# Kernel tuning notes

Hardware: AMD Instinct MI355X
Metric: run time of the kernel (lower is better)

## Reference

```python
import jax, jax.numpy as jnp
from jax import lax

D_MODEL = 1024
BATCH = 32
SEQ = 256
DEPTH = 2
DEC_BATCH = 2
DEC_SEQ = 2048
PAST_LEN = 512

GRID_W = 64
EPS = 1e-6
N_BRANCH = 3
D_RNN = 1024
LRU_HEADS = 8
LRU_BLOCK = D_RNN // LRU_HEADS
LRU_CONV_W = 4
LRU_C = 8.0
N_HEADS = 8
N_KV_HEADS = 2
KV_GROUPS = N_HEADS // N_KV_HEADS
HEAD_DIM = 128
D_ATTN = N_HEADS * HEAD_DIM
D_KV = N_KV_HEADS * HEAD_DIM
WINDOW = 128
BLOCK_Q = 128
ROPE_BASE = 10000.0
NEG_INF = -1e30
D_POOL = 1024
POOL_WINDOWS = (2, 4, 8, 16)
POOL_GROUP = D_POOL // len(POOL_WINDOWS)
D_IN = D_RNN + D_ATTN + 2 * D_KV + D_POOL + N_BRANCH * D_MODEL
D_FF = 2816
FFN_CONV_W = 3


def rmsnorm(x, g):
    xf = x.astype(jnp.float32)
    xf = xf * lax.rsqrt(jnp.mean(xf * xf, axis=-1, keepdims=True) + EPS)
    return xf.astype(x.dtype) * g


def dwconv(x, w, b, pad_left):
    T = x.shape[1]
    width = w.shape[0]
    xp = jnp.pad(x, ((0, 0), (pad_left, width - 1 - pad_left), (0, 0)))
    y = xp[:, 0:T] * w[0]
    for k in range(1, width):
        y = y + xp[:, k:k + T] * w[k]
    return y + b


def linear_scan(a, b, h0):
    b = b.at[:, 0].add(a[:, 0] * h0)

    def combine(left, right):
        a_l, b_l = left
        a_r, b_r = right
        return a_l * a_r, a_r * b_l + b_r

    _, h = lax.associative_scan(combine, (a, b), axis=1)
    return h


def rglru_direction(x, wa, ba, wx, bx, lam, h0):
    B, T, _ = x.shape
    xb = x.reshape(B, T, LRU_HEADS, LRU_BLOCK)
    r = jax.nn.sigmoid(jnp.einsum('bthi,hij->bthj', xb, wa).reshape(B, T, D_RNN) + ba)
    i = jax.nn.sigmoid(jnp.einsum('bthi,hij->bthj', xb, wx).reshape(B, T, D_RNN) + bx)
    log_a = -LRU_C * r * jax.nn.softplus(-lam)
    a = jnp.exp(log_a)
    b = jnp.sqrt(-jnp.expm1(2.0 * log_a)) * (i * x)
    return linear_scan(a, b, h0)


def rglru_bidir(x, p, h0):
    xf = x.astype(jnp.float32)
    h0 = h0.astype(jnp.float32)
    hf = rglru_direction(xf, p['lru_wa'][0], p['lru_ba'][0], p['lru_wx'][0], p['lru_bx'][0],
                         p['lru_lambda'][0], h0[:, 0])
    hb = jnp.flip(rglru_direction(jnp.flip(xf, 1), p['lru_wa'][1], p['lru_ba'][1], p['lru_wx'][1],
                                  p['lru_bx'][1], p['lru_lambda'][1], h0[:, 1]), 1)
    final = jnp.stack([hf[:, -1], hb[:, 0]], axis=1)
    return (hf + hb).astype(x.dtype), final.astype(x.dtype)


def rope_half(x, pos):
    nf = x.shape[-1] // 2
    freqs = ROPE_BASE ** (-jnp.arange(nf, dtype=jnp.float32) / nf)
    ang = pos.astype(jnp.float32)[:, None] * freqs[None, :]
    cos = jnp.cos(ang)[None, :, None, :]
    sin = jnp.sin(ang)[None, :, None, :]
    xf = x.astype(jnp.float32)
    x1, x2 = xf[..., :nf], xf[..., nf:]
    return jnp.concatenate([x1 * cos - x2 * sin, x1 * sin + x2 * cos], axis=-1)


def axial_rope(x):
    T = x.shape[1]
    rows = T // GRID_W
    row, col = jnp.meshgrid(jnp.arange(rows), jnp.arange(GRID_W), indexing='ij')
    half = x.shape[-1] // 2
    out = jnp.concatenate([rope_half(x[..., :half], row.reshape(-1)),
                           rope_half(x[..., half:], col.reshape(-1))], axis=-1)
    return out.astype(x.dtype)


def sink_logits(sink, B):
    return jnp.broadcast_to(sink.astype(jnp.float32).reshape(1, N_KV_HEADS, KV_GROUPS, 1, 1),
                            (B, N_KV_HEADS, KV_GROUPS, BLOCK_Q, 1))


def attn_context(q, k, v, sink):
    B, S = q.shape[:2]
    scale = HEAD_DIM ** -0.5
    sink_b = sink_logits(sink, B)

    def block(j):
        qj = lax.dynamic_slice_in_dim(q, j * BLOCK_Q, BLOCK_Q, axis=1)
        qj = qj.reshape(B, BLOCK_Q, N_KV_HEADS, KV_GROUPS, HEAD_DIM)
        s = jnp.einsum('bqkgd,bckd->bkgqc', qj, k).astype(jnp.float32) * scale
        pr = jax.nn.softmax(jnp.concatenate([s, sink_b], axis=-1), axis=-1)[..., :S]
        o = jnp.einsum('bkgqc,bckd->bqkgd', pr.astype(v.dtype), v)
        return o.reshape(B, BLOCK_Q, D_ATTN)

    out = lax.map(block, jnp.arange(S // BLOCK_Q))
    return jnp.transpose(out, (1, 0, 2, 3)).reshape(B, S, D_ATTN)


def attn_latent(q, k, v, kc, vc, sink):
    B, T = q.shape[:2]
    Lc = kc.shape[1]
    span = BLOCK_Q + 2 * WINDOW
    scale = HEAD_DIM ** -0.5
    kp = jnp.pad(k, ((0, 0), (WINDOW, WINDOW), (0, 0), (0, 0)))
    vp = jnp.pad(v, ((0, 0), (WINDOW, WINDOW), (0, 0), (0, 0)))
    sink_b = sink_logits(sink, B)

    def block(j):
        start = j * BLOCK_Q
        qj = lax.dynamic_slice_in_dim(q, start, BLOCK_Q, axis=1)
        qj = qj.reshape(B, BLOCK_Q, N_KV_HEADS, KV_GROUPS, HEAD_DIM)
        kj = lax.dynamic_slice_in_dim(kp, start, span, axis=1)
        vj = lax.dynamic_slice_in_dim(vp, start, span, axis=1)
        qpos = start + jnp.arange(BLOCK_Q)
        kpos = start - WINDOW + jnp.arange(span)
        valid = ((jnp.abs(qpos[:, None] - kpos[None, :]) <= WINDOW)
                 & (kpos >= 0)[None, :] & (kpos < T)[None, :])
        s_w = jnp.einsum('bqkgd,bwkd->bkgqw', qj, kj).astype(jnp.float32) * scale
        s_w = jnp.where(valid, s_w, NEG_INF)
        s_c = jnp.einsum('bqkgd,bckd->bkgqc', qj, kc).astype(jnp.float32) * scale
        pr = jax.nn.softmax(jnp.concatenate([s_w, s_c, sink_b], axis=-1), axis=-1)
        o = (jnp.einsum('bkgqw,bwkd->bqkgd', pr[..., :span].astype(vj.dtype), vj)
             + jnp.einsum('bkgqc,bckd->bqkgd', pr[..., span:span + Lc].astype(vc.dtype), vc))
        return o.reshape(B, BLOCK_Q, D_ATTN)

    out = lax.map(block, jnp.arange(T // BLOCK_Q))
    return jnp.transpose(out, (1, 0, 2, 3)).reshape(B, T, D_ATTN)


def multiscale_pool(x, w, scale):
    B, T, _ = x.shape
    xf = x.astype(jnp.float32)
    csum = jnp.concatenate([jnp.zeros((B, 1, D_POOL), jnp.float32), jnp.cumsum(xf, axis=1)], axis=1)
    t = jnp.arange(T)
    parts = []
    for gi, win in enumerate(POOL_WINDOWS):
        c0, c1 = gi * POOL_GROUP, (gi + 1) * POOL_GROUP
        lo = jnp.clip(t - win // 2, 0, T)
        hi = jnp.clip(t + win // 2, 0, T)
        cnt = (hi - lo).astype(jnp.float32)[None, :, None]
        mean = (csum[:, hi, c0:c1] - csum[:, lo, c0:c1]) / cnt
        parts.append(mean - xf[..., c0:c1])
    pooled = jnp.stack(parts, axis=2).astype(x.dtype)
    y = jnp.einsum('btgi,gij->btgj', pooled, w).reshape(B, T, D_POOL)
    return y * scale


def trunk_layer(x, mod, p, ctx_k, ctx_v, ctx_h):
    latent = ctx_k is not None
    B, T, _ = x.shape
    shift1, scale1, gate1, shift2, scale2, gate2 = jnp.split(mod, 6, axis=-1)
    h = rmsnorm(x, p['norm1']) * (1.0 + scale1) + shift1
    proj = h @ p['w_in']
    s0 = D_RNN
    s1 = s0 + D_ATTN
    s2 = s1 + D_KV
    s3 = s2 + D_KV
    s4 = s3 + D_POOL
    xa, q, k, v, xc, g = (proj[..., :s0], proj[..., s0:s1], proj[..., s1:s2],
                          proj[..., s2:s3], proj[..., s3:s4], proj[..., s4:])
    xa = dwconv(xa, p['lru_conv'], p['lru_conv_b'], LRU_CONV_W // 2)
    h0 = ctx_h if latent else jnp.zeros((B, 2, D_RNN), x.dtype)
    ya, h_final = rglru_bidir(xa, p, h0)
    q = q.reshape(B, T, N_HEADS, HEAD_DIM)
    k = k.reshape(B, T, N_KV_HEADS, HEAD_DIM)
    v = v.reshape(B, T, N_KV_HEADS, HEAD_DIM)
    if latent:
        yb = attn_latent(axial_rope(q), axial_rope(k), v, ctx_k, ctx_v, p['attn_sink'])
    else:
        yb = attn_context(q, k, v, p['attn_sink'])
    yc = multiscale_pool(xc, p['pool_w'], p['pool_scale'])
    gates = jax.nn.sigmoid(g + p['b_gate']).reshape(B, T, N_BRANCH, D_MODEL)
    merged = (gates[:, :, 0] * (ya @ p['w_branch'][0])
              + gates[:, :, 1] * (yb @ p['w_branch'][1])
              + gates[:, :, 2] * (yc @ p['w_branch'][2]))
    x = x + gate1 * (merged @ p['w_out'])
    h2 = rmsnorm(x, p['norm2']) * (1.0 + scale2) + shift2
    up = h2 @ p['ffn_up']
    gff = dwconv(up[..., :D_FF], p['ffn_conv'], p['ffn_conv_b'], FFN_CONV_W // 2)
    x = x + gate2 * ((jax.nn.gelu(gff) * up[..., D_FF:]) @ p['ffn_down'])
    return x, k, v, h_final


def setup_inputs(seed: int = 0) -> dict:
    key = jax.random.key(seed)
    ks = iter(jax.random.split(key, 32))

    def nrm(shape, s):
        return jax.random.normal(next(ks), shape, jnp.float32) * s

    u = jax.random.uniform(next(ks), (DEPTH, 2, D_RNN), jnp.float32, minval=0.9, maxval=0.999)
    a0 = u ** (1.0 / LRU_C)
    lru_lambda = jnp.log(a0) - jnp.log1p(-a0)
    return {
        'x_prompt': nrm((BATCH, SEQ, D_MODEL), 1.0),
        'x_sample': nrm((DEC_BATCH, DEC_SEQ, D_MODEL), 1.0),
        'cache_k': nrm((DEC_BATCH, DEPTH, PAST_LEN, N_KV_HEADS, HEAD_DIM), 1.0),
        'cache_v': nrm((DEC_BATCH, DEPTH, PAST_LEN, N_KV_HEADS, HEAD_DIM), 1.0),
        'state_lru': nrm((DEC_BATCH, DEPTH, 2, D_RNN), 0.5),
        'c': nrm((DEC_BATCH, D_MODEL), 1.0),
        'c_ctx': nrm((D_MODEL,), 1.0),
        'w_ada': nrm((DEPTH, D_MODEL, 6 * D_MODEL), 0.5 * D_MODEL ** -0.5),
        'b_ada': nrm((DEPTH, 6 * D_MODEL), 0.02),
        'norm1': 1.0 + nrm((DEPTH, D_MODEL), 0.05),
        'norm2': 1.0 + nrm((DEPTH, D_MODEL), 0.05),
        'w_in': nrm((DEPTH, D_MODEL, D_IN), D_MODEL ** -0.5),
        'b_gate': nrm((DEPTH, N_BRANCH * D_MODEL), 0.1),
        'lru_conv': nrm((DEPTH, LRU_CONV_W, D_RNN), LRU_CONV_W ** -0.5),
        'lru_conv_b': nrm((DEPTH, D_RNN), 0.02),
        'lru_wa': nrm((DEPTH, 2, LRU_HEADS, LRU_BLOCK, LRU_BLOCK), LRU_BLOCK ** -0.5),
        'lru_ba': nrm((DEPTH, 2, D_RNN), 0.1),
        'lru_wx': nrm((DEPTH, 2, LRU_HEADS, LRU_BLOCK, LRU_BLOCK), LRU_BLOCK ** -0.5),
        'lru_bx': nrm((DEPTH, 2, D_RNN), 0.1),
        'lru_lambda': lru_lambda,
        'attn_sink': nrm((DEPTH, N_HEADS), 0.5),
        'pool_w': nrm((DEPTH, len(POOL_WINDOWS), POOL_GROUP, POOL_GROUP), POOL_GROUP ** -0.5),
        'pool_scale': 1.0 + nrm((DEPTH, D_POOL), 0.05),
        'w_branch': nrm((DEPTH, N_BRANCH, D_MODEL, D_MODEL), D_MODEL ** -0.5),
        'w_out': nrm((DEPTH, D_MODEL, D_MODEL), D_MODEL ** -0.5),
        'ffn_up': nrm((DEPTH, D_MODEL, 2 * D_FF), D_MODEL ** -0.5),
        'ffn_conv': nrm((DEPTH, FFN_CONV_W, D_FF), FFN_CONV_W ** -0.5),
        'ffn_conv_b': nrm((DEPTH, D_FF), 0.02),
        'ffn_down': nrm((DEPTH, D_FF, D_MODEL), D_FF ** -0.5),
        'final_norm': 1.0 + nrm((D_MODEL,), 0.05),
    }


def reference(x_prompt, x_sample, cache_k, cache_v, state_lru, c, c_ctx, w_ada, b_ada, norm1, norm2,
              w_in, b_gate, lru_conv, lru_conv_b, lru_wa, lru_ba, lru_wx, lru_bx, lru_lambda, attn_sink,
# ... rest of the reference not shown
```

## Files before the change

kernel.hip:

```cpp
#include <hip/hip_runtime.h>
#include <hip/hip_cooperative_groups.h>
#include <cstdio>
namespace cg = cooperative_groups;

#define LAS __attribute__((address_space(3)))
typedef unsigned short bf16_t;
typedef short bf16x8 __attribute__((ext_vector_type(8)));
typedef float f32x4 __attribute__((ext_vector_type(4)));
typedef unsigned u32x4 __attribute__((ext_vector_type(4)));
typedef unsigned u32x2 __attribute__((ext_vector_type(2)));
typedef short bf16x4 __attribute__((ext_vector_type(4)));

constexpr int MROWS = 12288, MCTX = 8192;
constexpr size_t S24 = (size_t)MROWS * 1024 * 2;
constexpr size_t OFF_WIN = 0;
constexpr size_t OFF_WBR = OFF_WIN + (size_t)6656 * 1024 * 2;
constexpr size_t OFF_WOUT = OFF_WBR + (size_t)3 * 1024 * 1024 * 2;
constexpr size_t OFF_WUP = OFF_WOUT + (size_t)1024 * 1024 * 2;
constexpr size_t OFF_WDN = OFF_WUP + (size_t)5632 * 1024 * 2;
constexpr size_t OFF_GW = OFF_WDN + (size_t)1024 * 2816 * 2;
constexpr size_t OFF_PW = OFF_GW + (size_t)2 * 8 * 256 * 128 * 2;
constexpr size_t OFF_MOD = OFF_PW + (size_t)4 * 256 * 256 * 2;
constexpr size_t OFF_CK = OFF_MOD + (size_t)2 * 3 * 6144 * 4;
constexpr size_t OFF_CV = OFF_CK + (size_t)2 * 2 * 512 * 256 * 2;
constexpr size_t OFF_ROPE = OFF_CV + (size_t)2 * 2 * 512 * 256 * 2;
constexpr size_t OFF_SUMM = OFF_ROPE + (size_t)2 * 64 * 32 * 4;
constexpr size_t OFF_BAR = OFF_SUMM + (size_t)2 * 2 * 16 * 1024 * 2 * 4;
constexpr size_t OFF_ACT0 = OFF_BAR + 16384;
constexpr size_t OFF_XAQ = OFF_ACT0;
constexpr size_t OFF_XC = OFF_XAQ + 2 * S24;
constexpr size_t OFF_KB = OFF_XC + S24;
constexpr size_t OFF_VB = OFF_KB + (size_t)MROWS * 256 * 2;
constexpr size_t OFF_GT = OFF_VB + (size_t)MROWS * 256 * 2;
constexpr size_t OFF_YB = OFF_GT + S24;
constexpr size_t OFF_PL = OFF_YB + S24;
constexpr size_t OFF_YA = OFF_PL + S24;
constexpr size_t OFF_H = OFF_YA + S24;
constexpr size_t OFF_END = OFF_H + S24;
constexpr size_t OFF_ACT = OFF_XAQ;
constexpr size_t OFF_SU = OFF_END;
constexpr size_t OFF_SV = OFF_SU + (size_t)192 * 4 * 2816 * 2;
constexpr size_t OFF_END2 = OFF_SV + (size_t)192 * 2 * 2816 * 2;
constexpr size_t OUT_K = (size_t)MROWS * 1024;
constexpr size_t OUT_V = OUT_K + (size_t)32 * 2 * 256 * 256;
constexpr size_t OUT_H = OUT_V + (size_t)32 * 2 * 256 * 256;

struct Params {
    const float *x_prompt, *x_sample, *cache_k, *cache_v, *state_lru, *c, *c_ctx, *w_ada, *b_ada, *norm1, *norm2,
        *w_in, *b_gate, *lru_conv, *lru_conv_b, *lru_wa, *lru_ba, *lru_wx, *lru_bx, *lru_lambda, *attn_sink,
        *pool_w, *pool_scale, *w_branch, *w_out, *ffn_up, *ffn_conv, *ffn_conv_b, *ffn_down, *final_norm;
    float* out; unsigned char* ws;
};

typedef float f32x2_ __attribute__((ext_vector_type(2)));
typedef __bf16 bf16x2_ __attribute__((ext_vector_type(2)));
__device__ __forceinline__ unsigned pack2(float a, float b) { const f32x2_ v = {a, b}; const bf16x2_ r = __builtin_convertvector(v, bf16x2_); return __builtin_bit_cast(unsigned, r); }
__device__ __forceinline__ unsigned short f2bf(float f) { return (unsigned short)(pack2(f, f) & 0xffffu); }
__device__ __forceinline__ float bf2f(unsigned short b) { return __uint_as_float(((unsigned)b) << 16); }
__device__ __forceinline__ int otid() { int t = threadIdx.x; asm volatile("" : "+v"(t)); return t; }
__device__ __forceinline__ float sigmoidf_(float x) { return __builtin_amdgcn_rcpf(1.0f + __expf(-x)); }

constexpr int HTB = 128 * 64 * 2;
__device__ __forceinline__ int lds_byte(int r, int c) { const int st = (r >> 4) * 2 + (c >> 5), rr = r & 15, cc = c & 31, ob = rr * 64 + cc * 2; return st * 1024 + (ob ^ (((ob >> 9) & 1) << 5)); }
__device__ __forceinline__ void stage_rc(int b, int& R, int& C) { const int st = b / 1024, sb = b % 1024, swz = sb ^ (((sb >> 9) & 1) << 5); R = (st >> 1) * 16 + swz / 64; C = (st & 1) * 32 + (swz % 64) / 2; }

struct Unit { const char* a; const char* b; int pm, pn, z, row0, m192; };
struct Sched {
    const char* A; const char* B; int lda, ldb, acol, nM, nN, G, c, tm;
    __device__ __forceinline__ bool next(int i, Unit& u) const {
        const long L = (long)i * G + c; const int nwg = nM * nN; if (L >= nwg) return false;
        int wgid = (int)L; { const int q = nwg / 8, r = nwg % 8, xcd = wgid % 8, off = wgid / 8; wgid = (xcd < r ? xcd * (q + 1) : r * (q + 1) + (xcd - r) * q) + off; }
        const int nig = 8 * nN, gid = wgid / nig, fm = gid * 8, gsz = (nM - fm) < 8 ? (nM - fm) : 8;
        u.pm = fm + ((wgid % nig) % gsz); u.pn = (wgid % nig) / gsz;
        u.a = A + ((size_t)u.pm * tm * lda + (size_t)u.pn * acol) * 2; u.b = B + (size_t)u.pn * 256 * ldb * 2; u.z = 0; u.row0 = u.pm * tm; u.m192 = (tm == 192); return true;
    }
};
struct MergeSched {
    const char* ws; int lda, ldb, c;
    __device__ __forceinline__ bool next(int i, Unit& u) const {
        if (c >= 192 || i >= 6) return false;
        const int nN = 4;
        int wgid = c; { const int q = 24, xcd = wgid % 8, off = wgid / 8; wgid = xcd * q + off; }
        const int nig = 8 * nN, gid = wgid / nig, fm = gid * 8;
        u.pm = fm + ((wgid % nig) % 8); u.pn = (wgid % nig) / 8; u.z = i; u.row0 = u.pm * 256; u.m192 = 0;
        const int j = i >> 1;
        const size_t aoff = (size_t)u.row0 * 1024 * 2;
        size_t ao = OFF_H, bo = OFF_WIN + (size_t)3584 * 1024 * 2;
        if (i & 1) { bo = OFF_WBR; ao = OFF_YA; if (j == 1) ao = OFF_YB; if (j == 2) ao = OFF_XC; }
        u.a = ws + ao + aoff; u.b = ws + bo + ((size_t)j * 1024 + (size_t)u.pn * 256) * 1024 * 2;
        return true;
    }
};

template <class Epi, class SchedT, bool M192 = false>
__device__ __forceinline__ void gemm_phase(LAS unsigned char* lds, const SchedT& S, const int K_, const Epi& E) {
    int K = K_; asm volatile("" : "+s"(K));
    int tid_ = threadIdx.x; asm volatile("" : "+v"(tid_));
    const int tid = tid_, wid = __builtin_amdgcn_readfirstlane(tid >> 6), lane = tid & 63, wr = wid >> 2, wc = wid & 3, fr = lane & 15, fq = lane >> 4;
    const int nt = K / 64;
    unsigned voffA[2], voffB[2];
#pragma unroll
    for (int i = 0; i < 2; ++i) { int R, C; stage_rc(tid * 16 + i * 8192, R, C); voffA[i] = (unsigned)(R * S.lda + C) * 2u; voffB[i] = (unsigned)(R * S.ldb + C) * 2u; }
    const size_t kstep = 128;
    const size_t hstepA = (size_t)128 * S.lda * 2, hstepB = (size_t)128 * S.ldb * 2;
    const unsigned ldsw = (unsigned)wid * 1024u;
    const int aoff = lds_byte(wr * 64 + fr, fq * 8), boff = lds_byte(wc * 32 + fr, fq * 8);
#define G_SA(b, h) (((b) * 2 + (h)) * HTB)
#define G_SB(b, h) ((4 + (b) * 2 + (h)) * HTB)
#define G_STAGE(bufoff, gbase, voff) do { _Pragma("unroll") for (int _i = 0; _i < 2; ++_i) \
        __builtin_amdgcn_global_load_lds((const unsigned*)((const char*)(gbase) + (voff)[_i]), (LAS unsigned*)(lds + (bufoff) + ldsw + _i * 8192), 16, 0, 0); } while (0)
#define G_LDA(dst, b, h) do { _Pragma("unroll") for (int m = 0; m < 4; ++m) _Pragma("unroll") for (int k = 0; k < 2; ++k) dst[m][k] = *(const LAS bf16x8*)(lds + G_SA(b, h) + aoff + m * 2048 + k * 1024); } while (0)
#define G_LDB(dst, b, h) do { _Pragma("unroll") for (int n = 0; n < 2; ++n) _Pragma("unroll") for (int k = 0; k < 2; ++k) dst[n][k] = *(const LAS bf16x8*)(lds + G_SB(b, h) + boff + n * 2048 + k * 1024); } while (0)
#define G_MMA(ai, bj, At, Bt) do { if (M192 && (ai) == 1 && wr == 1) break; __builtin_amdgcn_s_setprio(1); _Pragma("unroll") for (int m = 0; m < 4; ++m) _Pragma("unroll") for (int n = 0; n < 2; ++n) _Pragma("unroll") for (int k = 0; k < 2; ++k) \
        acc[ai][bj][m][n] = __builtin_amdgcn_mfma_f32_16x16x32_bf16(Bt[n][k], At[m][k], acc[ai][bj][m][n], 0, 0, 0); __builtin_amdgcn_s_setprio(0); } while (0)
#define G_WAIT_V(n) asm volatile("s_waitcnt vmcnt(" #n ")" ::: "memory")
#define G_WAIT_L(n) asm volatile("s_waitcnt lgkmcnt(" #n ")" ::: "memory")
#define G_BAR __builtin_amdgcn_s_barrier()
#define G_SCHED __builtin_amdgcn_sched_barrier(0)
    Unit cur, nxt; int ui = 0;
    if (!S.next(0, cur)) return;
    f32x4 acc[2][2][4][2];
#pragma unroll
    for (int a = 0; a < 2; ++a)
#pragma unroll
        for (int b = 0; b < 2; ++b)
#pragma unroll
            for (int m = 0; m < 4; ++m)
#pragma unroll
                for (int n = 0; n < 2; ++n) acc[a][b][m][n] = (f32x4){0.f, 0.f, 0.f, 0.f};
    bf16x8 At[4][2], B0[2][2], B1[2][2];
    const char* cA = cur.a; const char* cB = cur.b;
    G_STAGE(G_SB(0, 0), cB, voffB); G_STAGE(G_SA(0, 0), cA, voffA); G_STAGE(G_SB(0, 1), cB + hstepB, voffB); G_STAGE(G_SA(0, 1), cA + hstepA, voffA);
    if (wr == 1) G_BAR;
    G_WAIT_V(4); G_BAR;
    G_STAGE(G_SB(1, 0), cB + kstep, voffB); G_STAGE(G_SA(1, 0), cA + kstep, voffA); G_STAGE(G_SB(1, 1), cB + hstepB + kstep, voffB);
    G_WAIT_V(6); G_BAR;
    for (;;) {
        const bool has_next = S.next(ui + 1, nxt);
        const char* nA = has_next ? nxt.a : cA; const char* nB = has_next ? nxt.b : cB;
        for (int t = 0; t < nt; t += 2) {
            const bool last = (t == nt - 2);
            const char* a1 = cA + (size_t)(t + 1) * kstep;
            const char* a2 = last ? nA : cA + (size_t)(t + 2) * kstep; const char* b2 = last ? nB : cB + (size_t)(t + 2) * kstep;
            const char* a3 = a2 + kstep; const char* b3 = b2 + kstep;
            G_LDB(B0, 0, 0); G_SCHED; G_LDA(At, 0, 0); G_STAGE(G_SA(1, 1), a1 + hstepA, voffA);
            G_WAIT_L(8); G_BAR; G_WAIT_L(0); G_MMA(0, 0, At, B0); G_BAR; G_SCHED;
            G_LDB(B1, 0, 1); G_STAGE(G_SB(0, 0), b2, voffB);
            G_BAR; G_WAIT_L(0); G_MMA(0, 1, At, B1); G_BAR;
            G_LDA(At, 0, 1); G_STAGE(G_SA(0, 0), a2, voffA);
            G_BAR; G_WAIT_L(0); G_MMA(1, 0, At, B0); G_BAR; G_SCHED;
            G_STAGE(G_SB(0, 1), b2 + hstepB, voffB);
            G_WAIT_V(6); G_BAR; G_MMA(1, 1, At, B1); G_BAR;
            G_LDB(B0, 1, 0); G_SCHED; G_LDA(At, 1, 0); G_STAGE(G_SA(0, 1), a2 + hstepA, voffA);
            G_WAIT_L(8); G_BAR; G_WAIT_L(0); G_MMA(0, 0, At, B0); G_BAR; G_SCHED;
            G_LDB(B1, 1, 1); G_STAGE(G_SB(1, 0), b3, voffB);
            G_BAR; G_WAIT_L(0); G_MMA(0, 1, At, B1); G_BAR;
            G_LDA(At, 1, 1); G_STAGE(G_SA(1, 0), a3, voffA);
            G_BAR; G_WAIT_L(0); G_MMA(1, 0, At, B0); G_BAR; G_SCHED;
            G_STAGE(G_SB(1, 1), b3 + hstepB, voffB);
            G_WAIT_V(6); G_BAR; G_MMA(1, 1, At, B1); G_BAR;
        }
        E(acc, cur, wr, wc, fr, fq);
        if (!has_next) break;
#pragma unroll
        for (int a = 0; a < 2; ++a)
#pragma unroll
            for (int b = 0; b < 2; ++b)
#pragma unroll
                for (int m = 0; m < 4; ++m)
#pragma unroll
                    for (int n = 0; n < 2; ++n) acc[a][b][m][n] = (f32x4){0.f, 0.f, 0.f, 0.f};
        cur = nxt; cA = nA; cB = nB; ++ui;
    }
    G_WAIT_V(0);
    if (wr == 0) G_BAR;
    G_BAR;
#undef G_SA
#undef G_SB
#undef G_STAGE
#undef G_LDA
#undef G_LDB
#undef G_MMA
#undef G_WAIT_V
#undef G_WAIT_L
#undef G_BAR
#undef G_SCHED
}

#define EPI_LOOP_BEGIN \
    _Pragma("unroll") for (int ai = 0; ai < 2; ++ai) _Pragma("unroll") for (int m = 0; m < 4; ++m) { const int row = u.pm * 256 + wr * 64 + fr + ai * 128 + m * 16; \
    _Pragma("unroll") for (int bj = 0; bj < 2; ++bj) _Pragma("unroll") for (int n = 0; n < 2; ++n) { const int cl = wc * 32 + 4 * fq + bj * 128 + n * 16; const f32x4 v = acc[ai][bj][m][n];
#define EPI_LOOP_END } }

__device__ __forceinline__ int seq_group(int row) { return row < MCTX ? 0 : 1 + ((row - MCTX) >> 11); }

struct EpiIn {
    bf16_t* xaq; bf16_t* xc; bf16_t* kb; bf16_t* vb; float* outk; float* outv; const float* rc; int l;
    __device__ __forceinline__ void operator()(const f32x4 (&acc)[2][2][4][2], const Unit& u, int wr, int wc, int fr, int fq) const {
        const int pn = u.pn; const bool qk = pn >= 4 && pn <= 8;
        bf16_t* dst; int ld, cbase; float* fo = nullptr;
        if (pn < 4) { dst = xaq; ld = 1024; cbase = pn * 256; }
        else if (pn < 8) { dst = xaq + (size_t)MROWS * 1024; ld = 1024; cbase = pn * 256 - 1024; }
        else if (pn == 8) { dst = kb; ld = 256; cbase = 0; fo = outk; }
        else if (pn == 9) { dst = vb; ld = 256; cbase = 0; fo = outv; }
        else { dst = xc; ld = 1024; cbase = pn * 256 - 2560; }
        const int hh = wc >> 1, i0 = 16 * (wc & 1) + 4 * fq;
        const int c1 = cbase + (qk ? 64 * hh + i0 : wc * 32 + 4 * fq), dc = qk ? 32 : 16;
        const bool rope = qk && u.pm >= 32;
#pragma unroll
        for (int ai = 0; ai < 2; ++ai) {
            f32x4 csm[4], snm[4];
#pragma unroll
            for (int m = 0; m < 4; ++m) { csm[m] = (f32x4){1.f, 1.f, 1.f, 1.f}; snm[m] = (f32x4){0.f, 0.f, 0.f, 0.f};
                if (rope) { const int row = u.pm * 256 + wr * 64 + fr + ai * 128 + m * 16; const int t = (row - MCTX) & 2047; const int pos = hh == 0 ? (t >> 6) : (t & 63);
                    csm[m] = *(const f32x4*)(rc + pos * 32 + i0); snm[m] = *(const f32x4*)(rc + 2048 + pos * 32 + i0); } }
#pragma unroll
            for (int m = 0; m < 4; ++m) {
                const int row = u.pm * 256 + wr * 64 + fr + ai * 128 + m * 16;
                const f32x4 cs = csm[m], sn = snm[m];
                bf16_t* dp = dst + (size_t)row * ld + c1;
                float* fp = fo + ((size_t)(((row >> 8) * 2 + l) * 256 + (row & 255))) * 256 + c1;
#pragma unroll
                for (int bj = 0; bj < 2; ++bj) {
                    const f32x4 x1 = acc[ai][bj][m][0], x2 = acc[ai][bj][m][1];
                    const f32x4 o1 = x1 * cs - x2 * sn, o2 = x1 * sn + x2 * cs;
                    uint2 p1, p2; p1.x = pack2(o1[0], o1[1]); p1.y = pack2(o1[2], o1[3]); p2.x = pack2(o2[0], o2[1]); p2.y = pack2(o2[2], o2[3]);
                    *(uint2*)(dp + bj * 128) = p1; *(uint2*)(dp + bj * 128 + dc) = p2;
                    if (fo != nullptr && row < MCTX) { *(f32x4*)(fp + bj * 128) = o1; *(f32x4*)(fp + bj * 128 + dc) = o2; }
                }
            }
        }
    }
};
struct EpiGate {
    bf16_t* gt; const float* bias;
    __device__ __forceinline__ void operator()(const f32x4 (&acc)[2][2][4][2], const Unit& u, int wr, int wc, int fr, int fq) const {
        const int c0 = u.pn * 256 + wc * 32 + 4 * fq;
        f32x4 bb[4];
#pragma unroll
        for (int g = 0; g < 4; ++g) bb[g] = *(const f32x4*)(bias + c0 + (g >> 1) * 128 + (g & 1) * 16);
#pragma unroll
        for (int ai = 0; ai < 2; ++ai) { if (ai == 1 && u.m192 && wr == 1) continue;
#pragma unroll
            for (int m = 0; m < 4; ++m) { const int row = u.row0 + wr * 64 + fr + ai * 128 + m * 16;
#pragma unroll
                for (int g = 0; g < 4; ++g) { const f32x4 v = acc[ai][g >> 1][m][g & 1];
                    uint2 pk; pk.x = pack2(sigmoidf_(v[0] + bb[g][0]), sigmoidf_(v[1] + bb[g][1])); pk.y = pack2(sigmoidf_(v[2] + bb[g][2]), sigmoidf_(v[3] + bb[g][3]));
                    *(uint2*)(gt + (size_t)row * 1024 + c0 + (g >> 1) * 128 + (g & 1) * 16) = pk; } } }
    }
};
template <int j> struct EpiBranch {
    const bf16_t* gt; float* tmp; bf16_t* mg;
    __device__ __forceinline__ void operator()(const f32x4 (&acc)[2][2][4][2], const Unit& u, int wr, int wc, int fr, int fq) const {
        const int c0 = u.pn * 256 + wc * 32 + 4 * fq;
#pragma unroll
        for (int ai = 0; ai < 2; ++ai) { if (ai == 1 && u.m192 && wr == 1) continue;
#pragma unroll
            for (int m = 0; m < 4; ++m) {
                const unsigned ro = (unsigned)(u.row0 + wr * 64 + fr + ai * 128 + m * 16) * 1024u + (unsigned)c0;
                uint2 gp[4]; f32x4 tv[4];
#pragma unroll
                for (int g = 0; g < 4; ++g) { const unsigned o = ro + (g >> 1) * 128 + (g & 1) * 16;
                    gp[g] = *(const uint2*)(gt + o); tv[g] = (f32x4){0.f, 0.f, 0.f, 0.f}; if (j != 0) tv[g] = *(const f32x4*)(tmp + o); }
#pragma unroll
                for (int g = 0; g < 4; ++g) { const unsigned o = ro + (g >> 1) * 128 + (g & 1) * 16;
                    const f32x4 v = acc[ai][g >> 1][m][g & 1];
                    f32x4 r = tv[g];
                    r[0] += v[0] * bf2f((unsigned short)(gp[g].x & 0xffff)); r[1] += v[1] * bf2f((unsigned short)(gp[g].x >> 16));
                    r[2] += v[2] * bf2f((unsigned short)(gp[g].y & 0xffff)); r[3] += v[3] * bf2f((unsigned short)(gp[g].y >> 16));
                    if (j != 2) *(f32x4*)(tmp + o) = r;
                    else { uint2 pk; pk.x = pack2(r[0], r[1]); pk.y = pack2(r[2], r[3]); *(uint2*)(mg + o) = pk; } }
            } }
    }
};
struct EpiMerge {
    bf16_t* gt; const float* bgate; float* tmp; bf16_t* mg;
    __device__ __forceinline__ void operator()(const f32x4 (&acc)[2][2][4][2], const Unit& u, int wr, int wc, int fr, int fq) const {
        const int j = u.z >> 1;
        if ((u.z & 1) == 0) { EpiGate E{gt, bgate + j * 1024}; E(acc, u, wr, wc, fr, fq); }
        else if (j == 0) { EpiBranch<0> E{gt, tmp, mg}; E(acc, u, wr, wc, fr, fq); }
        else if (j == 1) { EpiBranch<1> E{gt, tmp, mg}; E(acc, u, wr, wc, fr, fq); }
        else { EpiBranch<2> E{gt, tmp, mg}; E(acc, u, wr, wc, fr, fq); }
    }
};
struct EpiRes {
    float* x; const float* mod; int goff; const float* xa; const float* xb;
    __device__ __forceinline__ const float* src(unsigned o) const { return o < (unsigned)MCTX * 1024u ? xa + o : xb + (o - (unsigned)MCTX * 1024u); }
    __device__ __forceinline__ void operator()(const f32x4 (&acc)[2][2][4][2], const Unit& u, int wr, int wc, int fr, int fq) const {
        const int c0 = u.pn * 256 + wc * 32 + 4 * fq;
        const int sg0 = seq_group(u.row0), sg1 = seq_group(u.row0 + (u.m192 ? 191 : 255));
        if (sg0 == sg1) {
            const float* gsrc = mod + sg0 * 6144 + goff;
            f32x4 gg[4];
#pragma unroll
            for (int g = 0; g < 4; ++g) gg[g] = *(const f32x4*)(gsrc + c0 + (g >> 1) * 128 + (g & 1) * 16);
#pragma unroll
            for (int ai = 0; ai < 2; ++ai) { if (ai == 1 && u.m192 && wr == 1) continue;
#pragma unroll
                for (int mp = 0; mp < 2; ++mp) {
                    const unsigned ro = (unsigned)(u.row0 + wr * 64 + fr + ai * 128 + mp * 32) * 1024u + (unsigned)c0;
                    f32x4 xv[8];
#pragma unroll
                    for (int k = 0; k < 8; ++k) { const int g = k & 3; xv[k] = *(const f32x4*)src(ro + (k >> 2) * 16384 + (g >> 1) * 128 + (g & 1) * 16); }
#pragma unroll
                    for (int k = 0; k < 8; ++k) { const int g = k & 3, m = mp * 2 + (k >> 2); *(f32x4*)(x + (ro + (k >> 2) * 16384 + (g >> 1) * 128 + (g & 1) * 16)) = xv[k] + gg[g] * acc[ai][g >> 1][m][g & 1]; }
                } }
        } else {
#pragma unroll
            for (int ai = 0; ai < 2; ++ai) { if (ai == 1 && u.m192 && wr == 1) continue;
#pragma unroll
                for (int m = 0; m < 4; ++m) {
                    const int row = u.row0 + wr * 64 + fr + ai * 128 + m * 16;
                    const float* gsrc = mod + seq_group(row) * 6144 + goff + c0;
                    const unsigned ro = (unsigned)row * 1024u + (unsigned)c0;
                    f32x4 xv[4], gv[4];
#pragma unroll
                    for (int g = 0; g < 4; ++g) { xv[g] = *(const f32x4*)src(ro + (g >> 1) * 128 + (g & 1) * 16); gv[g] = *(const f32x4*)(gsrc + (g >> 1) * 128 + (g & 1) * 16); }
#pragma unroll
                    for (int g = 0; g < 4; ++g) *(f32x4*)(x + (ro + (g >> 1) * 128 + (g & 1) * 16)) = xv[g] + gv[g] * acc[ai][g >> 1][m][g & 1];
                } }
        }
    }
};
struct EpiBf {
    bf16_t* dst; int ld;
    __device__ __forceinline__ void operator()(const f32x4 (&acc)[2][2][4][2], const Unit& u, int wr, int wc, int fr, int fq) const {
        EPI_LOOP_BEGIN
            const int col = u.pn * 256 + cl;
            uint2 pk; pk.x = pack2(v[0], v[1]); pk.y = pack2(v[2], v[3]);
            *(uint2*)(dst + (size_t)row * ld + col) = pk;
        EPI_LOOP_END
    }
};
__device__ __forceinline__ float dpp_f(float old, float src, const int ctrl_sel) {
    const int o = __float_as_int(old), v = __float_as_int(src);
    int r;
    if (ctrl_sel == 0) r = __builtin_amdgcn_update_dpp(o, v, 0x111, 0xf, 0xf, false);
    else if (ctrl_sel == 1) r = __builtin_amdgcn_update_dpp(o, v, 0x101, 0xf, 0xf, false);
    else if (ctrl_sel == 2) r = __builtin_amdgcn_update_dpp(o, v, 0x121, 0xf, 0xf, false);
    else r = __builtin_amdgcn_update_dpp(o, v, 0x12f, 0xf, 0xf, false);
    return __int_as_float(r);
}
__device__ __forceinline__ float gelu_tanh(float x) { const float y = 0.7978845608028654f * (x + 0.044715f * x * x * x); const float t = 1.0f - 2.0f * __builtin_amdgcn_rcpf(1.0f + __expf(2.0f * y)); return 0.5f * x * (1.0f + t); }
struct EpiUp {
    bf16_t* act; bf16_t* su; bf16_t* sv; const float* cw; const float* cb;
    __device__ __forceinline__ void operator()(const f32x4 (&acc)[2][2][4][2], const Unit& u, int wr, int wc, int fr, int fq) const {
#pragma unroll
        for (int n = 0; n < 2; ++n) {
            const int ch = u.pn * 128 + wc * 32 + 16 * n + 4 * fq;
            const f32x4 w0 = *(const f32x4*)(cw + ch), w1 = *(const f32x4*)(cw + 2816 + ch), w2 = *(const f32x4*)(cw + 5632 + ch), bb = *(const f32x4*)(cb + ch);
#pragma unroll
            for (int ai = 0; ai < 2; ++ai) {
                const int rowg = u.row0 + ai * 128 + wr * 64;
                f32x4 ub[4];
#pragma unroll
                for (int m = 0; m < 4; ++m)
#pragma unroll
                    for (int e = 0; e < 4; ++e) ub[m][e] = bf2f(f2bf(acc[ai][0][m][n][e]));
#pragma unroll
                for (int m = 0; m < 4; ++m) {
                    const int row = rowg + m * 16 + fr;
                    f32x4 r;
#pragma unroll
                    for (int e = 0; e < 4; ++e) {
                        const float pl = m > 0 ? dpp_f(0.f, ub[m > 0 ? m - 1 : 0][e], 2) : 0.f;
                        const float pv = dpp_f(pl, ub[m][e], 0);
                        const float nl = m < 3 ? dpp_f(0.f, ub[m < 3 ? m + 1 : 3][e], 3) : 0.f;
                        const float nv = dpp_f(nl, ub[m][e], 1);
                        const float gff = w0[e] * pv + w1[e] * ub[m][e] + w2[e] * nv + bb[e];
                        r[e] = gelu_tanh(gff) * bf2f(f2bf(acc[ai][1][m][n][e]));
                    }
                    const bool edge = (m == 0 && fr == 0) || (m == 3 && fr == 15);
                    if (!edge) { uint2 pk; pk.x = pack2(r[0], r[1]); pk.y = pack2(r[2], r[3]); *(uint2*)(act + (size_t)row * 2816 + ch) = pk; }
                    if ((m == 0 && fr < 2) || (m == 3 && fr >= 14)) {
                        const int slot = m == 0 ? fr : fr - 12; const int g64 = rowg >> 6;
                        uint2 pk; pk.x = pack2(ub[m][0], ub[m][1]); pk.y = pack2(ub[m][2], ub[m][3]);
                        *(uint2*)(su + ((size_t)g64 * 4 + slot) * 2816 + ch) = pk;
                        if (edge) { const f32x4 vv = acc[ai][1][m][n]; uint2 pv2; pv2.x = pack2(vv[0], vv[1]); pv2.y = pack2(vv[2], vv[3]); *(uint2*)(sv + ((size_t)g64 * 2 + (m == 0 ? 0 : 1)) * 2816 + ch) = pv2; }
                    }
                }
            }
        }
    }
};
struct EpiPool {
    bf16_t* dst; const float* scale;
    __device__ __forceinline__ void operator()(const f32x4 (&acc)[2][2][4][2], const Unit& u, int wr, int wc, int fr, int fq) const {
        const int c0 = u.pn * 256 + wc * 32 + 4 * fq;
        f32x4 sc[4];
#pragma unroll
        for (int g = 0; g < 4; ++g) sc[g] = *(const f32x4*)(scale + c0 + (g >> 1) * 128 + (g & 1) * 16);
#pragma unroll
        for (int ai = 0; ai < 2; ++ai)
#pragma unroll
            for (int m = 0; m < 4; ++m) { const int row = u.pm * 256 + wr * 64 + fr + ai * 128 + m * 16;
#pragma unroll
                for (int g = 0; g < 4; ++g) { const f32x4 v = acc[ai][g >> 1][m][g & 1] * sc[g];
                    uint2 pk; pk.x = pack2(v[0], v[1]); pk.y = pack2(v[2], v[3]);
                    *(uint2*)(dst + (size_t)row * 1024 + c0 + (g >> 1) * 128 + (g & 1) * 16) = pk; } }
    }
};

struct WPtrs { const float *w_in, *w_branch, *lru_wa, *lru_wx, *pool_w, *w_out, *ffn_up, *ffn_down; unsigned char* ws; };
struct TileDesc { const float* src; int lds_; bf16_t* dst; int ldd, k0, n0, perm, nd; };
__device__ __forceinline__ int swap45(int p) { return (p & ~48) | ((p & 16) << 1) | ((p & 32) >> 1); }
__device__ __forceinline__ TileDesc weight_tile(const WPtrs& P, int l, int t) {
    unsigned char* ws = P.ws; TileDesc d; int r = t; d.perm = 0; d.nd = -1;
    if (r < 1664) { d.src = P.w_in + (size_t)l * 1024 * 6656; d.lds_ = 6656; d.dst = (bf16_t*)(ws + OFF_WIN); d.ldd = 1024; d.k0 = (r / 104) * 64; d.n0 = (r % 104) * 64; d.perm = (d.n0 >= 1024 && d.n0 < 2304) ? 1 : 0; }
    else if ((r -= 1664) < 128) { const int mat = r / 64; r %= 64; const int dh = r / 4; r %= 4;
        d.src = (mat ? P.lru_wx : P.lru_wa) + (size_t)(l * 16 + dh) * 128 * 128; d.lds_ = 128; d.dst = (bf16_t*)(ws + OFF_GW) + (size_t)dh * 256 * 128 + (size_t)mat * 128 * 128; d.ldd = 128; d.k0 = (r / 2) * 64; d.n0 = (r % 2) * 64; }
    else if ((r -= 128) < 64) { const int g = r / 16; r %= 16; d.src = P.pool_w + (size_t)(l * 4 + g) * 256 * 256; d.lds_ = 256; d.dst = (bf16_t*)(ws + OFF_PW) + (size_t)g * 256 * 256; d.ldd = 256; d.k0 = (r / 4) * 64; d.n0 = (r % 4) * 64; }
    else if ((r -= 64) < 768) { const int j = r / 256; r %= 256; d.src = P.w_branch + (size_t)(l * 3 + j) * 1024 * 1024; d.lds_ = 1024; d.dst = (bf16_t*)(ws + OFF_WBR) + (size_t)j * 1024 * 1024; d.ldd = 1024; d.k0 = (r / 16) * 64; d.n0 = (r % 16) * 64; }
    else if ((r -= 768) < 256) { d.src = P.w_out + (size_t)l * 1024 * 1024; d.lds_ = 1024; d.dst = (bf16_t*)(ws + OFF_WOUT); d.ldd = 1024; d.k0 = (r / 16) * 64; d.n0 = (r % 16) * 64; }
    else if ((r -= 256) < 1408) { d.src = P.ffn_up + (size_t)l * 1024 * 5632; d.lds_ = 5632; d.dst = (bf16_t*)(ws + OFF_WUP); d.ldd = 1024; d.k0 = (r / 88) * 64; d.n0 = (r % 88) * 64;
        { const int isv = d.n0 >= 2816, c0 = isv ? d.n0 - 2816 : d.n0; d.nd = (c0 >> 7) * 256 + (c0 & 127) + (isv ? 128 : 0); } }
    else { r -= 1408; d.src = P.ffn_down + (size_t)l * 2816 * 1024; d.lds_ = 1024; d.dst = (bf16_t*)(ws + OFF_WDN); d.ldd = 2816; d.k0 = (r / 16) * 64; d.n0 = (r % 16) * 64; }
    return d;
}
__device__ __noinline__ void convert_weights_(const float* p0, const float* p1, const float* p2, const float* p3, const float* p4, const float* p5, const float* p6, const float* p7, unsigned char* pws,
                                              int l, LAS unsigned char* lds, int t_begin, int t_end, int first, int stride) {
    const WPtrs P{p0, p1, p2, p3, p4, p5, p6, p7, pws};
    LAS bf16_t* sm = (LAS bf16_t*)lds;
    const int tid = otid();
    const int kk0 = tid >> 4, n4 = (tid & 15) * 4, nn = tid >> 3, ck = tid & 7;
    int t = t_begin + first;
    if (t >= t_end) return;
    TileDesc d = weight_tile(P, l, t);
    f32x4 v0 = *(const f32x4*)(d.src + (size_t)(d.k0 + kk0) * d.lds_ + d.n0 + n4), v1 = *(const f32x4*)(d.src + (size_t)(d.k0 + kk0 + 32) * d.lds_ + d.n0 + n4);
    for (;;) {
        __syncthreads();
#pragma unroll
        for (int e = 0; e < 4; ++e) { sm[(n4 + e) * 72 + kk0] = f2bf(v0[e]); sm[(n4 + e) * 72 + kk0 + 32] = f2bf(v1[e]); }
        __syncthreads();
        const TileDesc cur = d; const int tn = t + stride; const bool more = tn < t_end;
        if (more) { d = weight_tile(P, l, tn); v0 = *(const f32x4*)(d.src + (size_t)(d.k0 + kk0) * d.lds_ + d.n0 + n4); v1 = *(const f32x4*)(d.src + (size_t)(d.k0 + kk0 + 32) * d.lds_ + d.n0 + n4); }
// ... 317 lines not shown
template <int MODE, int NSC>
__device__ void lru_unit(const Params& P, int l, int s, int cchunk, int h, LAS unsigned char* lds) {
    int tid_ = threadIdx.x; asm volatile("" : "+v"(tid_));
    const int tid = tid_, w = tid >> 6, lane = tid & 63, fr = lane & 15, fq = lane >> 4;
    const bool lat = s >= 32; const int T = lat ? 2048 : 256; const int row0 = lat ? MCTX + (s - 32) * 2048 : s * 256; const int t0 = cchunk * (NSC * 64);
    const bf16_t* XA = (const bf16_t*)(P.ws + OFF_XAQ);
    constexpr int RUN = NSC * 2;
    {
        const int ck = tid & 15, ch = h * 128 + ck * 8, tr = (tid >> 4) * RUN;
        const float* cw = P.lru_conv + (size_t)l * 4096 + ch; const float* cb = P.lru_conv_b + l * 1024 + ch;
        bf16x8 xr[RUN + 3];
#pragma unroll
        for (int i = 0; i < RUN + 3; ++i) { const int tt = t0 + tr + i - 2; xr[i] = (bf16x8){0, 0, 0, 0, 0, 0, 0, 0};
            if (tt >= 0 && tt < T) xr[i] = *(const bf16x8*)(XA + (size_t)(row0 + tt) * 1024 + ch); }
        float wk[4][8], bk[8];
#pragma unroll
        for (int e = 0; e < 8; ++e) { bk[e] = cb[e];
#pragma unroll
            for (int k = 0; k < 4; ++k) wk[k][e] = cw[k * 1024 + e]; }
        __syncthreads();
#pragma unroll
        for (int i = 0; i < RUN; ++i) {
            float a8[8];
#pragma unroll
            for (int e = 0; e < 8; ++e) { a8[e] = bk[e];
#pragma unroll
                for (int k = 0; k < 4; ++k) a8[e] += wk[k][e] * bf2f((unsigned short)xr[i + k][e]); }
            u32x4 o; o.x = pack2(a8[0], a8[1]); o.y = pack2(a8[2], a8[3]); o.z = pack2(a8[4], a8[5]); o.w = pack2(a8[6], a8[7]);
            *(LAS u32x4*)(lds + (tr + i) * 272 + ck * 16) = o;
        }
    }
    __syncthreads();
    lru_dir<MODE, 0, NSC>(P, l, s, cchunk, h, lds, w, fr, fq);
    lru_dir<MODE, 1, NSC>(P, l, s, cchunk, h, lds, w, fr, fq);
    if (MODE == 0) {
        bf16_t* YA = (bf16_t*)(P.ws + OFF_YA);
        __syncthreads();
#pragma unroll
        for (int it = 0; it < 2 * NSC; ++it) { const int t = (tid >> 4) + it * 32, ck = tid & 15;
            const u32x4 v = *(const LAS u32x4*)(lds + YT_OFF + t * 272 + ck * 16);
            *(u32x4*)(YA + (size_t)(row0 + t0 + t) * 1024 + h * 128 + ck * 8) = v; }
    }
}

#define XB_TMO      128
#define XB_XCNT(j)  (256  + 64 * (j))
#define XB_XSUB(j)  (1280 + 64 * (j))
#define XB_XGEN(j)  (2304 + 64 * (j))
#define XB_TOP      3328
#define XB_TOPGEN   3392
#define XCD_BAR_WORDS 3456
#define XB_SPIN_CAP (1u << 18)
__device__ __forceinline__ unsigned xb_ld(unsigned* p)              { return __hip_atomic_load(p, __ATOMIC_RELAXED, __HIP_MEMORY_SCOPE_AGENT); }
__device__ __forceinline__ unsigned xb_add(unsigned* p, unsigned v) { return __hip_atomic_fetch_add(p, v, __ATOMIC_RELAXED, __HIP_MEMORY_SCOPE_AGENT); }
__device__ __forceinline__ unsigned xb_xcc_id() { return (unsigned)__builtin_amdgcn_s_getreg((3 << 11) | 20) & 0xFu; }
#define XB_SPIN(cond, bar) do { unsigned _sp = 0; while (cond) { __builtin_amdgcn_s_sleep(1); \
    if ((++_sp & 255u) == 0u) { if (xb_ld(&(bar)[XB_TMO])) break; if (_sp > XB_SPIN_CAP) { atomicAdd(&(bar)[XB_TMO], 1u); break; } } } } while (0)
struct XcdBarrier { unsigned* bar; unsigned x; volatile LAS unsigned* st; };
__device__ __forceinline__ XcdBarrier xcd_barrier_post(unsigned* bar, volatile LAS unsigned* st) {
    XcdBarrier b; b.bar = bar; b.x = xb_xcc_id(); b.st = st;
    if (threadIdx.x == 0) (void)xb_add(&bar[XB_XCNT(b.x)], 1u);
    return b;
}
__device__ __forceinline__ void xcd_barrier_complete(unsigned* bar, unsigned x, unsigned& nloc, unsigned& nx) {
    const unsigned G = gridDim.x * gridDim.y * gridDim.z;
    unsigned sum, cnt, mine, sp = 0u;
    for (;;) {
        sum = 0u; cnt = 0u; mine = 0u;
#pragma unroll
        for (unsigned j = 0; j < 16; ++j) { const unsigned c = xb_ld(&bar[XB_XCNT(j)]); sum += c; cnt += (c > 0u) ? 1u : 0u; mine = (j == x) ? c : mine; }
        if (sum == G) break;
        __builtin_amdgcn_s_sleep(1);
        if ((++sp & 255u) == 0u) { if (xb_ld(&bar[XB_TMO])) break; if (sp > XB_SPIN_CAP) { atomicAdd(&bar[XB_TMO], 1u); break; } }
    }
    nloc = mine > 0u ? mine : 1u; nx = cnt > 0u ? cnt : 1u;
}
__device__ __noinline__ void xcd_barrier_(unsigned* bbar, unsigned bx, volatile LAS unsigned* bst) {
    XcdBarrier b; b.bar = bbar; b.x = bx; b.st = bst;
    asm volatile("s_waitcnt vmcnt(0)" ::: "memory");
    __syncthreads();
    if (threadIdx.x == 0) {
        unsigned* bar = b.bar;
        __builtin_amdgcn_s_waitcnt(0);
        unsigned nloc = b.st[0], nx = b.st[1];
        if (nloc == 0u) { xcd_barrier_complete(bar, b.x, nloc, nx); b.st[0] = nloc; b.st[1] = nx; }
        const unsigned old = xb_add(&bar[XB_XSUB(b.x)], 1u);
        const unsigned gen = old / nloc;
        if (old + 1u == (gen + 1u) * nloc) {
            __builtin_amdgcn_fence(__ATOMIC_RELEASE, "agent");
            asm volatile("s_waitcnt vmcnt(0)" ::: "memory");
            const unsigned og = xb_add(&bar[XB_TOP], 1u);
            const unsigned tg = og / nx;
            if (og + 1u == (tg + 1u) * nx) xb_add(&bar[XB_TOPGEN], 1u);
            else XB_SPIN(xb_ld(&bar[XB_TOPGEN]) == tg, bar);
            __builtin_amdgcn_fence(__ATOMIC_ACQUIRE, "agent");
            xb_add(&bar[XB_XGEN(b.x)], 1u);
            asm volatile("s_waitcnt vmcnt(0)" ::: "memory");
        } else {
            XB_SPIN(xb_ld(&bar[XB_XGEN(b.x)]) == gen, bar);
            __builtin_amdgcn_fence(__ATOMIC_ACQUIRE, "agent");
            asm volatile("s_waitcnt vmcnt(0)" ::: "memory");
        }
    }
    __syncthreads();
}

#ifndef REPMASK
#define REPMASK 0
#endif
#define REPLOOP(i) _Pragma("unroll 1") for (int rep_ = 0; rep_ < 1 + ((REPMASK >> (i)) & 1); ++rep_)
__global__ __launch_bounds__(512, 2) void mega(Params P) {
    extern __shared__ __attribute__((aligned(16))) unsigned char shm[];
    LAS unsigned char* lds = (LAS unsigned char*)shm;
    cg::grid_group grid = cg::this_grid();
    if (threadIdx.x == 0) *(LAS u32x4*)(lds + 147456) = (u32x4){0u, 0u, 0u, 0u};
    __syncthreads();
    const XcdBarrier xb = xcd_barrier_post((unsigned*)(P.ws + OFF_BAR), (volatile LAS unsigned*)(lds + 147456));
    const int G = gridDim.x, c = blockIdx.x;
    unsigned char* ws = P.ws;
    float* X = P.out;
    bf16_t* H = (bf16_t*)(ws + OFF_H);
    const float* MOD = (const float*)(ws + OFF_MOD);

    REPLOOP(12) phase0(P, lds);
    if (gridDim.x == 0x7fffffffu) grid.sync();
    REPLOOP(11) xcd_barrier_(xb.bar, xb.x, xb.st);
    for (int l = 0; l < 2; ++l) {
        const float* mod = MOD + (size_t)l * 3 * 6144;
        const bool hide = (G == 256);
        { const int te = hide ? (l == 0 ? 1856 : 0) : 4992; if (te > 0) convert_weights(P, l, lds, 0, te, c, G); }
        const float* xa0 = l == 0 ? P.x_prompt : X; const float* xb0 = l == 0 ? P.x_sample : X + (size_t)MCTX * 1024;
        REPLOOP(1) norm_phase(xa0, xb0, P.norm1 + l * 1024, mod, 0, 1024, H);
        REPLOOP(11) xcd_barrier_(xb.bar, xb.x, xb.st);
        REPLOOP(2) { Sched S{(const char*)H, (const char*)(ws + OFF_WIN), 1024, 1024, 0, 48, 14, G, c, 256};
          EpiIn E{(bf16_t*)(ws + OFF_XAQ), (bf16_t*)(ws + OFF_XC), (bf16_t*)(ws + OFF_KB), (bf16_t*)(ws + OFF_VB), P.out + OUT_K, P.out + OUT_V, (const float*)(ws + OFF_ROPE), l};
          gemm_phase(lds, S, 1024, E); }
        if (hide && l == 0 && c >= 160) convert_weights(P, l, lds, 1856, 2624, c - 160, G - 160);
        REPLOOP(11) xcd_barrier_(xb.bar, xb.x, xb.st);
        REPLOOP(3) pool_phase((const bf16_t*)(ws + OFF_XC), (bf16_t*)(ws + OFF_PL));
        for (int it = c; it < 1280; it += G) {
            if (it < 256) { REPLOOP(4) attn_unit(P, l, it, lds); }
            else if (it < 512) { const int v = it - 256; REPLOOP(5) lru_unit<0, 4>(P, l, v >> 3, 0, v & 7, lds); }
            else if (it < 768) { const int q = it - 512; REPLOOP(5) lru_unit<1, 2>(P, l, 32 + (q >> 7), (q >> 3) & 15, q & 7, lds); }
            else { REPLOOP(7) attn_unit(P, l, it - 768 + 256, lds); }
        }
        REPLOOP(11) xcd_barrier_(xb.bar, xb.x, xb.st);
        { Sched S{(const char*)(ws + OFF_PL), (const char*)(ws + OFF_PW), 1024, 256, 256, 48, 4, G, c, 256};
          EpiPool E{(bf16_t*)(ws + OFF_XC), P.pool_scale + l * 1024};
          gemm_phase(lds, S, 256, E); }
#ifndef NO_LRU
        for (int it = G - 1 - c; it < 256; it += G) lru_unit<0, 2>(P, l, 32 + (it >> 7), (it >> 3) & 15, it & 7, lds);
#endif
        REPLOOP(11) xcd_barrier_(xb.bar, xb.x, xb.st);
        REPLOOP(6) { MergeSched S{(const char*)ws, 1024, 1024, c};
          EpiMerge E{(bf16_t*)(ws + OFF_GT), P.b_gate + l * 3072, (float*)(ws + OFF_XAQ), (bf16_t*)(ws + OFF_PL)};
          gemm_phase(lds, S, 1024, E); }
        if (hide && c >= 192) convert_weights(P, l, lds, 2624, 4992, c - 192, G - 192);
        REPLOOP(11) xcd_barrier_(xb.bar, xb.x, xb.st);
        { Sched S{(const char*)(ws + OFF_PL), (const char*)(ws + OFF_WOUT), 1024, 1024, 0, 64, 4, G, c, 192};
          EpiRes E{X, mod, 2048, xa0, xb0};
          gemm_phase<EpiRes, Sched, true>(lds, S, 1024, E); }
        REPLOOP(11) xcd_barrier_(xb.bar, xb.x, xb.st);
        norm_phase(X, X + (size_t)MCTX * 1024, P.norm2 + l * 1024, mod, 3072, 4096, H);
        REPLOOP(11) xcd_barrier_(xb.bar, xb.x, xb.st);
        REPLOOP(9) { Sched S{(const char*)H, (const char*)(ws + OFF_WUP), 1024, 1024, 0, 48, 22, G, c, 256};
          EpiUp E{(bf16_t*)(ws + OFF_ACT), (bf16_t*)(ws + OFF_SU), (bf16_t*)(ws + OFF_SV), P.ffn_conv + (size_t)l * 3 * 2816, P.ffn_conv_b + l * 2816};
          gemm_phase(lds, S, 1024, E); }
        if (hide && l == 0 && c >= 32) convert_weights(P, l + 1, lds, 0, 2624, c - 32, G - 32);
        REPLOOP(11) xcd_barrier_(xb.bar, xb.x, xb.st);
        { Sched S{(const char*)(ws + OFF_ACT), (const char*)(ws + OFF_WDN), 2816, 2816, 0, 64, 4, G, c, 192};
          { Unit uu; for (int i = 0; S.next(i, uu); ++i) ffn_fix_groups((const bf16_t*)(ws + OFF_SU), (const bf16_t*)(ws + OFF_SV), (bf16_t*)(ws + OFF_ACT), P.ffn_conv + (size_t)l * 3 * 2816, P.ffn_conv_b + l * 2816, uu.row0 >> 6, 3);
            asm volatile("s_waitcnt vmcnt(0)" ::: "memory"); __syncthreads(); }
          EpiRes E{X, mod, 5120, X, X + (size_t)MCTX * 1024};
          gemm_phase<EpiRes, Sched, true>(lds, S, 2816, E); }
        REPLOOP(11) xcd_barrier_(xb.bar, xb.x, xb.st);
    }
    final_norm_phase(X, P.final_norm);
}

extern "C" void kernel_launch(void* const* d_in, const int* in_sizes, int n_in, void* d_out, int out_size, void* d_ws, size_t ws_size, hipStream_t stream) {
    constexpr size_t kDynLds = 147456 + 16;
    static int grid_blocks = 0;
    if (!grid_blocks) {
        int dev = 0, cus = 0, per_cu = 0;
        hipGetDevice(&dev);
        hipDeviceGetAttribute(&cus, hipDeviceAttributeMultiprocessorCount, dev);
        hipFuncSetAttribute((const void*)mega, hipFuncAttributeMaxDynamicSharedMemorySize, (int)kDynLds);
        hipOccupancyMaxActiveBlocksPerMultiprocessor(&per_cu, mega, 512, kDynLds);
        if (per_cu < 1) per_cu = 1;
        if (per_cu > 1) per_cu = 1;
        grid_blocks = cus * per_cu;
    }
    Params p{};
    const float** pp = (const float**)&p;
    for (int i = 0; i < 30; ++i) pp[i] = (const float*)d_in[i];
    p.out = (float*)d_out; p.ws = (unsigned char*)d_ws;
    if (ws_size < OFF_END2 + 262144) { fprintf(stderr, "workspace too small: %zu < %zu\n", ws_size, (size_t)OFF_END2 + 262144); }
    hipMemsetAsync((unsigned char*)d_ws + OFF_BAR, 0, 16384, stream);
    void* args[] = {&p};
    hipError_t e = hipLaunchCooperativeKernel((void*)mega, dim3(grid_blocks), dim3(512), args, kDynLds, stream);
    if (e != hipSuccess) fprintf(stderr, "cooperative launch failed: %s (grid %d)\n", hipGetErrorString(e), grid_blocks);
}
```

Before: 1.746 ms.

## Offload third-branch gate GEMM in merge phase to idle helper workgroups

In the merge phase, 192 workgroups previously each ran six GEMM units (three gate and three branch projections). Now owners run five units, and the third gate GEMM (z=4) is computed by otherwise idle workgroups (c>=192), each covering three tiles. The helpers write the gate into the merge buffer and signal completion with per-tile atomic counters. The owner's final branch epilogue spin-waits on that flag before reading the gate. This shortens the critical path of owner workgroups, at the cost of flag synchronisation, spin-wait latency, and the helpers' existing weight-conversion work being delayed.

Measured after the change: 1.726 ms. No clear change (-1.1%).

```diff
diff --git a/kernel.hip b/kernel.hip
--- a/kernel.hip
+++ b/kernel.hip
@@ -76,17 +76,19 @@
     }
 };
 struct MergeSched {
-    const char* ws; int lda, ldb, c;
+    const char* ws; int lda, ldb, c; bool helper;
     __device__ __forceinline__ bool next(int i, Unit& u) const {
-        if (c >= 192 || i >= 6) return false;
+        int owner, z; int c = this->c; asm volatile("" : "+s"(c));
+        if (!helper) { if (c >= 192 || i >= 5) return false; owner = c; z = i < 4 ? i : 5; }
+        else { const int hi = c - 192; if (hi < 0 || hi >= 64 || i >= 3) return false; owner = hi + 64 * i; z = 4; }
         const int nN = 4;
-        int wgid = c; { const int q = 24, xcd = wgid % 8, off = wgid / 8; wgid = xcd * q + off; }
+        int wgid = owner; { const int q = 24, xcd = wgid % 8, off = wgid / 8; wgid = xcd * q + off; }
         const int nig = 8 * nN, gid = wgid / nig, fm = gid * 8;
-        u.pm = fm + ((wgid % nig) % 8); u.pn = (wgid % nig) / 8; u.z = i; u.row0 = u.pm * 256; u.m192 = 0;
-        const int j = i >> 1;
+        u.pm = fm + ((wgid % nig) % 8); u.pn = (wgid % nig) / 8; u.z = z; u.row0 = u.pm * 256; u.m192 = 0;
+        const int j = z >> 1;
         const size_t aoff = (size_t)u.row0 * 1024 * 2;
         size_t ao = OFF_H, bo = OFF_WIN + (size_t)3584 * 1024 * 2;
-        if (i & 1) { bo = OFF_WBR; ao = OFF_YA; if (j == 1) ao = OFF_YB; if (j == 2) ao = OFF_XC; }
+        if (z & 1) { bo = OFF_WBR; ao = OFF_YA; if (j == 1) ao = OFF_YB; if (j == 2) ao = OFF_XC; }
         u.a = ws + ao + aoff; u.b = ws + bo + ((size_t)j * 1024 + (size_t)u.pn * 256) * 1024 * 2;
         return true;
     }
@@ -274,13 +276,32 @@
     }
 };
 struct EpiMerge {
-    bf16_t* gt; const float* bgate; float* tmp; bf16_t* mg;
+    bf16_t* gt; const float* bgate; float* tmp; bf16_t* mg; unsigned* flags;
     __device__ __forceinline__ void operator()(const f32x4 (&acc)[2][2][4][2], const Unit& u, int wr, int wc, int fr, int fq) const {
         const int j = u.z >> 1;
-        if ((u.z & 1) == 0) { EpiGate E{gt, bgate + j * 1024}; E(acc, u, wr, wc, fr, fq); }
+        if ((u.z & 1) == 0) {
+            EpiGate E{u.z == 4 ? mg : gt, bgate + j * 1024}; E(acc, u, wr, wc, fr, fq);
+            if (u.z == 4) {
+                asm volatile("s_waitcnt vmcnt(0)" ::: "memory");
+                unsigned old_ = 0u;
+                if (fr == 0 && fq == 0) old_ = __hip_atomic_fetch_add(flags + u.pm * 4 + u.pn, 1u, __ATOMIC_RELAXED, __HIP_MEMORY_SCOPE_AGENT);
+                old_ = (unsigned)__builtin_amdgcn_readfirstlane(old_);
+                if (old_ == 7u) {
+                    __builtin_amdgcn_fence(__ATOMIC_RELEASE, "agent");
+                    asm volatile("s_waitcnt vmcnt(0)" ::: "memory");
+                    if (fr == 0 && fq == 0) __hip_atomic_fetch_add(flags + u.pm * 4 + u.pn, 256u, __ATOMIC_RELAXED, __HIP_MEMORY_SCOPE_AGENT);
+                }
+            }
+        }
         else if (j == 0) { EpiBranch<0> E{gt, tmp, mg}; E(acc, u, wr, wc, fr, fq); }
         else if (j == 1) { EpiBranch<1> E{gt, tmp, mg}; E(acc, u, wr, wc, fr, fq); }
-        else { EpiBranch<2> E{gt, tmp, mg}; E(acc, u, wr, wc, fr, fq); }
+        else {
+            { unsigned* f = flags + u.pm * 4 + u.pn; unsigned sp = 0;
+              while ((unsigned)__builtin_amdgcn_readfirstlane(__hip_atomic_load(f, __ATOMIC_RELAXED, __HIP_MEMORY_SCOPE_AGENT)) < 256u) { __builtin_amdgcn_s_sleep(2); if (++sp > (1u << 20)) break; }
+              __builtin_amdgcn_fence(__ATOMIC_ACQUIRE, "agent");
+              asm volatile("s_waitcnt vmcnt(0)" ::: "memory"); }
+            EpiBranch<2> E{mg, tmp, mg}; E(acc, u, wr, wc, fr, fq);
+        }
     }
 };
 struct EpiRes {
@@ -904,8 +925,9 @@
         for (int it = G - 1 - c; it < 256; it += G) lru_unit<0, 2>(P, l, 32 + (it >> 7), (it >> 3) & 15, it & 7, lds);
 #endif
         REPLOOP(11) xcd_barrier_(xb.bar, xb.x, xb.st);
-        REPLOOP(6) { MergeSched S{(const char*)ws, 1024, 1024, c};
-          EpiMerge E{(bf16_t*)(ws + OFF_GT), P.b_gate + l * 3072, (float*)(ws + OFF_XAQ), (bf16_t*)(ws + OFF_PL)};
+        { unsigned* mflags = (unsigned*)(ws + OFF_BAR) + 3500 + l * 192;
+          MergeSched S{(const char*)ws, 1024, 1024, c, c >= 192};
+          EpiMerge E{(bf16_t*)(ws + OFF_GT), P.b_gate + l * 3072, (float*)(ws + OFF_XAQ), (bf16_t*)(ws + OFF_PL), mflags};
           gemm_phase(lds, S, 1024, E); }
         if (hide && c >= 192) convert_weights(P, l, lds, 2624, 4992, c - 192, G - 192);
         REPLOOP(11) xcd_barrier_(xb.bar, xb.x, xb.st);
```
